# Kernel optimization log

Hardware: AMD Instinct MI355X
Metric: run time of the kernel (lower is better)

The kernel has to match this reference:

```python
import math
import jax, jax.numpy as jnp
from jax import lax
import numpy as np

D_MODEL = 1024
BATCH = 8
SEQ = 8192
DEPTH = 2

GRID_W = 64
CTX_LEN = 256
N_BRANCH = 3
BRANCH_W = 1024
Q_BLOCK = 128
EPS = 1e-6
ROPE_BASE = 10000.0
NEG_INF = -1e30

MLA_HEADS = 8
MLA_NOPE = 64
MLA_ROPE = 32
MLA_V = 128
MLA_Q_RANK = 384
MLA_KV_RANK = 256

DIFF_HEADS = 8
DIFF_HD = 64
DIFF_V = 2 * DIFF_HD

SWA_HEADS = 16
SWA_KV_HEADS = 4
SWA_GROUP = SWA_HEADS // SWA_KV_HEADS
SWA_HD = 64
WINDOW = 128

IN_SPLITS = (MLA_Q_RANK, MLA_KV_RANK, MLA_ROPE,
             DIFF_HEADS * 2 * DIFF_HD, DIFF_HEADS * 2 * DIFF_HD, DIFF_HEADS * DIFF_V,
             SWA_HEADS * SWA_HD, SWA_KV_HEADS * SWA_HD, SWA_KV_HEADS * SWA_HD,
             N_BRANCH * BRANCH_W, N_BRANCH * D_MODEL)
D_IN = sum(IN_SPLITS)


def rms_norm(x, g):
    xf = x.astype(jnp.float32)
    y = xf * lax.rsqrt(jnp.mean(xf * xf, axis=-1, keepdims=True) + EPS)
    return (y * g.astype(jnp.float32)).astype(x.dtype)


def split_cols(p):
    idx = np.cumsum(np.array(IN_SPLITS))[:-1].tolist()
    return jnp.split(p, idx, axis=-1)


def axial_rope_tables(row, col, rot_dim):
    n_freq = rot_dim // 4
    inv_freq = ROPE_BASE ** (-jnp.arange(n_freq, dtype=jnp.float32) / n_freq)
    ang = jnp.concatenate([row.astype(jnp.float32)[:, None] * inv_freq,
                           col.astype(jnp.float32)[:, None] * inv_freq], axis=-1)
    return jnp.cos(ang), jnp.sin(ang)


def apply_rope(x, cos, sin):
    half = x.shape[-1] // 2
    x1, x2 = x[..., :half], x[..., half:]
    cs = cos[:, None, :].astype(x.dtype)
    sn = sin[:, None, :].astype(x.dtype)
    return jnp.concatenate([x1 * cs - x2 * sn, x2 * cs + x1 * sn], axis=-1)


def sweep_query_blocks(fn, *qs):
    b, n = qs[0].shape[:2]
    nb = n // Q_BLOCK
    blocked = tuple(jnp.moveaxis(q.reshape(b, nb, Q_BLOCK, *q.shape[2:]), 1, 0) for q in qs)
    out = lax.map(lambda args: fn(*args), (jnp.arange(nb),) + blocked)
    out = jnp.moveaxis(out, 0, 1)
    return out.reshape(b, n, *out.shape[3:])


def dense_attend(q, k, v):
    s = jnp.einsum('bqhd,bkhd->bhqk', q * (q.shape[-1] ** -0.5), k)
    p = jax.nn.softmax(s.astype(jnp.float32), axis=-1).astype(v.dtype)
    return jnp.einsum('bhqk,bkhd->bqhd', p, v)


def diff_attend(q, k, v, lam):
    s = jnp.einsum('bqhmd,bkhmd->bhmqk', q * (DIFF_HD ** -0.5), k)
    p = jax.nn.softmax(s.astype(jnp.float32), axis=-1)
    a = (p[:, :, 0] - lam * p[:, :, 1]).astype(v.dtype)
    return jnp.einsum('bhqk,bkhd->bqhd', a, v)


def diff_post(o, subln, lam_init):
    b, n = o.shape[:2]
    return (rms_norm(o, subln) * (1.0 - lam_init)).reshape(b, n, DIFF_HEADS * DIFF_V)


def sink_softmax(sink, parts):
    b, h, g, q = parts[0].shape[:4]
    sk = jnp.broadcast_to(sink.astype(jnp.float32).reshape(1, h, g, 1, 1), (b, h, g, q, 1))
    p = jax.nn.softmax(jnp.concatenate([sk] + [s.astype(jnp.float32) for s in parts], axis=-1), axis=-1)
    out, off = [], 1
    for s in parts:
        out.append(p[..., off:off + s.shape[-1]])
        off += s.shape[-1]
    return out


def mla_heads(qc, kvc, kr, q_norm, w_uq, kv_norm, w_ukv, rope):
    b, n = qc.shape[:2]
    q = (rms_norm(qc, q_norm) @ w_uq).reshape(b, n, MLA_HEADS, MLA_NOPE + MLA_ROPE)
    kv = (rms_norm(kvc, kv_norm) @ w_ukv).reshape(b, n, MLA_HEADS, MLA_NOPE + MLA_V)
    q_nope, q_rot = q[..., :MLA_NOPE], q[..., MLA_NOPE:]
    k_nope, v = kv[..., :MLA_NOPE], kv[..., MLA_NOPE:]
    k_rot = kr[:, :, None, :]
    if rope is not None:
        q_rot = apply_rope(q_rot, *rope)
        k_rot = apply_rope(k_rot, *rope)
    k_rot = jnp.broadcast_to(k_rot, (b, n, MLA_HEADS, MLA_ROPE))
    return (jnp.concatenate([q_nope, q_rot], axis=-1), jnp.concatenate([k_nope, k_rot], axis=-1), v)


def diff_heads(q, k, v, rope):
    b, n = q.shape[:2]
    q = q.reshape(b, n, 2 * DIFF_HEADS, DIFF_HD)
    k = k.reshape(b, n, 2 * DIFF_HEADS, DIFF_HD)
    if rope is not None:
        q = apply_rope(q, *rope)
        k = apply_rope(k, *rope)
    return (q.reshape(b, n, DIFF_HEADS, 2, DIFF_HD), k.reshape(b, n, DIFF_HEADS, 2, DIFF_HD),
            v.reshape(b, n, DIFF_HEADS, DIFF_V))


def swa_heads(q, k, v, rope):
    b, n = q.shape[:2]
    q = q.reshape(b, n, SWA_HEADS, SWA_HD)
    k = k.reshape(b, n, SWA_KV_HEADS, SWA_HD)
    v = v.reshape(b, n, SWA_KV_HEADS, SWA_HD)
    if rope is not None:
        q = apply_rope(q, *rope)
        k = apply_rope(k, *rope)
    return q, k, v


def swa_latent(q, k, v, k_ctx, v_ctx, sink):
    b, n_seq = q.shape[:2]
    span = Q_BLOCK + 2 * WINDOW
    pad = ((0, 0), (WINDOW, WINDOW), (0, 0), (0, 0))
    kp, vp = jnp.pad(k, pad), jnp.pad(v, pad)

    def block(i, qb):
        start = i * Q_BLOCK
        kb = lax.dynamic_slice_in_dim(kp, start, span, axis=1)
        vb = lax.dynamic_slice_in_dim(vp, start, span, axis=1)
        qpos = start + jnp.arange(Q_BLOCK)
        kpos = start - WINDOW + jnp.arange(span)
        mask = (jnp.abs(qpos[:, None] - kpos[None, :]) <= WINDOW) & (kpos >= 0)[None, :] & (kpos < n_seq)[None, :]
        qg = qb.reshape(b, Q_BLOCK, SWA_KV_HEADS, SWA_GROUP, SWA_HD) * (SWA_HD ** -0.5)
        s_loc = jnp.where(mask, jnp.einsum('bqhgd,bkhd->bhgqk', qg, kb).astype(jnp.float32), NEG_INF)
        s_ctx = jnp.einsum('bqhgd,bkhd->bhgqk', qg, k_ctx)
        p_ctx, p_loc = sink_softmax(sink, (s_ctx, s_loc))
        o = (jnp.einsum('bhgqk,bkhd->bqhgd', p_ctx.astype(v.dtype), v_ctx)
             + jnp.einsum('bhgqk,bkhd->bqhgd', p_loc.astype(v.dtype), vb))
        return o.reshape(b, Q_BLOCK, SWA_HEADS * SWA_HD)

    return sweep_query_blocks(block, q)


def swa_context(q, k, v, sink):
    b, n = q.shape[:2]
    qg = q.reshape(b, n, SWA_KV_HEADS, SWA_GROUP, SWA_HD) * (SWA_HD ** -0.5)
    (p,) = sink_softmax(sink, (jnp.einsum('bqhgd,bkhd->bhgqk', qg, k),))
    o = jnp.einsum('bhgqk,bkhd->bqhgd', p.astype(v.dtype), v)
    return o.reshape(b, n, SWA_HEADS * SWA_HD)


def merge_branches(ys, z, gm, w_branch, w_out):
    terms = []
    for r, y in enumerate(ys):
        zr = z[..., r * BRANCH_W:(r + 1) * BRANCH_W]
        gr = gm[..., r * D_MODEL:(r + 1) * D_MODEL]
        terms.append(jax.nn.sigmoid(gr) * ((y * jax.nn.silu(zr)) @ w_branch[r]))
    return (terms[0] + terms[1] + terms[2]) @ w_out


def hybrid_layer(x, ctx, mod_lat, mod_ctx, rope_mla, rope_hd, norm_g, w_in,
                 mla_q_norm, mla_w_uq, mla_kv_norm, mla_w_ukv,
                 lam, lam_init, diff_subln, swa_sink, w_branch, w_out, need_ctx):
    shift, scale, gate = jnp.split(mod_lat[:, None, :], 3, axis=-1)
    shift_c, scale_c, gate_c = jnp.split(mod_ctx, 3, axis=-1)
    h_lat = rms_norm(x, norm_g) * (1.0 + scale) + shift
    h_ctx = rms_norm(ctx, norm_g) * (1.0 + scale_c) + shift_c
    qc_l, kvc_l, kr_l, dq_l, dk_l, dv_l, sq_l, sk_l, sv_l, z_l, gm_l = split_cols(h_lat @ w_in)
    qc_c, kvc_c, kr_c, dq_c, dk_c, dv_c, sq_c, sk_c, sv_c, z_c, gm_c = split_cols(h_ctx @ w_in)

    mq_l, mk_l, mv_l = mla_heads(qc_l, kvc_l, kr_l, mla_q_norm, mla_w_uq, mla_kv_norm, mla_w_ukv, rope_mla)
    mq_c, mk_c, mv_c = mla_heads(qc_c, kvc_c, kr_c, mla_q_norm, mla_w_uq, mla_kv_norm, mla_w_ukv, None)
    mk_all = jnp.concatenate([mk_c, mk_l], axis=1)
    mv_all = jnp.concatenate([mv_c, mv_l], axis=1)
    b, n = x.shape[:2]
    ya_l = sweep_query_blocks(lambda i, qb: dense_attend(qb, mk_all, mv_all), mq_l).reshape(b, n, BRANCH_W)

    dq_l, dk_l, dv_l = diff_heads(dq_l, dk_l, dv_l, rope_hd)
    dq_c, dk_c, dv_c = diff_heads(dq_c, dk_c, dv_c, None)
    dk_all = jnp.concatenate([dk_c, dk_l], axis=1)
    dv_all = jnp.concatenate([dv_c, dv_l], axis=1)
    yb_l = diff_post(sweep_query_blocks(lambda i, qb: diff_attend(qb, dk_all, dv_all, lam), dq_l),
                     diff_subln, lam_init)

    sq_l, sk_l, sv_l = swa_heads(sq_l, sk_l, sv_l, rope_hd)
    sq_c, sk_c, sv_c = swa_heads(sq_c, sk_c, sv_c, None)
    yc_l = swa_latent(sq_l, sk_l, sv_l, sk_c, sv_c, swa_sink)

    x = x + gate * merge_branches((ya_l, yb_l, yc_l), z_l, gm_l, w_branch, w_out)

    if need_ctx:
        bc, nc = ctx.shape[:2]
        ya_c = dense_attend(mq_c, mk_c, mv_c).reshape(bc, nc, BRANCH_W)
        yb_c = diff_post(diff_attend(dq_c, dk_c, dv_c, lam), diff_subln, lam_init)
        yc_c = swa_context(sq_c, sk_c, sv_c, swa_sink)
        ctx = ctx + gate_c * merge_branches((ya_c, yb_c, yc_c), z_c, gm_c, w_branch, w_out)
    return x, ctx


def setup_inputs(seed: int = 0) -> dict:
    key = jax.random.key(seed)
    ks = jax.random.split(key, 22)
    f32 = jnp.float32

    def nrm(k, shape, s):
        return jax.random.normal(k, shape, f32) * s

    L = DEPTH
    return {
        'x': nrm(ks[0], (BATCH, SEQ, D_MODEL), 1.0),
        'c': nrm(ks[1], (BATCH, D_MODEL), 1.0),
        'ctx': nrm(ks[2], (BATCH, CTX_LEN, D_MODEL), 1.0),
        'c_ctx': nrm(ks[3], (D_MODEL,), 1.0),
        'w_mod': nrm(ks[4], (L, D_MODEL, 3 * D_MODEL), D_MODEL ** -0.5),
        'b_mod': nrm(ks[5], (L, 3 * D_MODEL), 0.01),
        'norm_g': 1.0 + nrm(ks[6], (L, D_MODEL), 0.02),
        'w_in': nrm(ks[7], (L, D_MODEL, D_IN), D_MODEL ** -0.5),
        'mla_q_norm': 1.0 + nrm(ks[8], (L, MLA_Q_RANK), 0.02),
        'mla_w_uq': nrm(ks[9], (L, MLA_Q_RANK, MLA_HEADS * (MLA_NOPE + MLA_ROPE)), MLA_Q_RANK ** -0.5),
        'mla_kv_norm': 1.0 + nrm(ks[10], (L, MLA_KV_RANK), 0.02),
        'mla_w_ukv': nrm(ks[11], (L, MLA_KV_RANK, MLA_HEADS * (MLA_NOPE + MLA_V)), MLA_KV_RANK ** -0.5),
        'diff_lq1': nrm(ks[12], (L, DIFF_HD), 0.1),
        'diff_lk1': nrm(ks[13], (L, DIFF_HD), 0.1),
        'diff_lq2': nrm(ks[14], (L, DIFF_HD), 0.1),
        'diff_lk2': nrm(ks[15], (L, DIFF_HD), 0.1),
        'diff_subln': 1.0 + nrm(ks[16], (L, DIFF_V), 0.02),
        'swa_sink': nrm(ks[17], (L, SWA_HEADS), 0.5),
        'w_branch': nrm(ks[18], (L, N_BRANCH, BRANCH_W, D_MODEL), BRANCH_W ** -0.5),
        'w_out': nrm(ks[19], (L, D_MODEL, D_MODEL), D_MODEL ** -0.5),
        'final_norm': 1.0 + nrm(ks[20], (D_MODEL,), 0.02),
    }


def reference(x, c, ctx, c_ctx, w_mod, b_mod, norm_g, w_in, mla_q_norm, mla_w_uq, mla_kv_norm, mla_w_ukv,
              diff_lq1, diff_lk1, diff_lq2, diff_lk2, diff_subln, swa_sink, w_branch, w_out, final_norm):
    n_lat = x.shape[1]
    ROWS = n_lat // GRID_W
# ... rest of the reference not shown
```

## Files before the change

### kernel.hip

```cpp
#include <hip/hip_runtime.h>
#include <hip/hip_cooperative_groups.h>
#include <cstdio>
#include <cstdint>
namespace cg = cooperative_groups;

#define DI __device__ __forceinline__
#define LAS __attribute__((address_space(3)))
__device__ __forceinline__ int tid_l() { int t = threadIdx.x; asm volatile("" : "+v"(t)); return t; }
__device__ __forceinline__ int bid_l() { int b = blockIdx.x; asm volatile("" : "+s"(b)); return b; }
__device__ __forceinline__ int lnd(int x) { asm volatile("" : "+s"(x)); return x; }
__device__ __forceinline__ int grd_l() { int g = gridDim.x; asm volatile("" : "+s"(g)); return g; }
typedef unsigned short bf16_t;
typedef short bf16x8 __attribute__((ext_vector_type(8)));
typedef short s16x4 __attribute__((ext_vector_type(4)));
typedef float f32x4 __attribute__((ext_vector_type(4)));
typedef float f32x16 __attribute__((ext_vector_type(16)));
typedef unsigned u32x4 __attribute__((ext_vector_type(4)));
typedef unsigned u32x2 __attribute__((ext_vector_type(2)));

constexpr int DM = 1024, NBATCH = 8, SEQ = 8192, CTX = 256, RB = CTX + SEQ;
constexpr int GB = 2, NGRP = NBATCH / GB, R = GB * RB;
constexpr int NP = 11520;
constexpr int C_QC = 0, C_KVC = 384, C_KR = 640, C_DQ = 768, C_DK = 1792, C_DV = 2816, C_SQ = 3840, C_SK = 4864, C_SV = 5120, C_Z = 5376, C_GM = 8448;
constexpr int D_IN = 11424;
constexpr float EPS = 1e-6f, LOG2E = 1.4426950408889634f;
constexpr float QS64 = 0.125f * LOG2E, QS96 = 0.10206207261596575f * LOG2E;
constexpr float NEGBIG = -1e30f, THR = 8.0f;

constexpr size_t al256(size_t x) { return (x + 255) & ~(size_t)255; }
constexpr size_t WS_WIN = 1u << 20;
constexpr size_t WS_WUQ = al256(WS_WIN + (size_t)2 * NP * 1024 * 2);
constexpr size_t WS_WUKV = al256(WS_WUQ + (size_t)2 * 768 * 384 * 2);
constexpr size_t WS_WB = al256(WS_WUKV + (size_t)2 * 1536 * 256 * 2);
constexpr size_t WS_WO3 = al256(WS_WB + (size_t)2 * 3 * 1024 * 1024 * 2);
constexpr size_t WS_COSH = al256(WS_WO3 + (size_t)2 * 1024 * 3072 * 2);
constexpr size_t WS_SINH = al256(WS_COSH + (size_t)SEQ * 32 * 4);
constexpr size_t WS_COSM = al256(WS_SINH + (size_t)SEQ * 32 * 4);
constexpr size_t WS_SINM = al256(WS_COSM + (size_t)SEQ * 16 * 4);
constexpr size_t WS_MODP = al256(WS_SINM + (size_t)SEQ * 16 * 4);
constexpr size_t WS_MOD = al256(WS_MODP + (size_t)16 * 2 * 9 * 3072 * 4);
constexpr size_t WS_CTX = al256(WS_MOD + (size_t)2 * 9 * 3072 * 4);
constexpr size_t WS_H = al256(WS_CTX + (size_t)NBATCH * CTX * DM * 4);
constexpr size_t WS_P = al256(WS_H + (size_t)R * DM * 2);
constexpr size_t WS_AQ = al256(WS_P + (size_t)R * NP * 2);
constexpr size_t WS_AKV = al256(WS_AQ + (size_t)R * 384 * 2);
constexpr size_t WS_QM = al256(WS_AKV + (size_t)R * 256 * 2);
constexpr size_t WS_KM = al256(WS_QM + (size_t)R * 768 * 2);
constexpr size_t WS_VM = al256(WS_KM + (size_t)R * 768 * 2);
constexpr size_t WS_OD = al256(WS_VM + (size_t)R * 1024 * 2);
constexpr size_t WS_END = al256(WS_OD + (size_t)R * 2048 * 4);
static_assert(WS_END <= ((size_t)1 << 30), "workspace map exceeds 1 GiB");

constexpr int LDS_BYTES = 155648, XB_LDS_OFF = 155136;

DI unsigned pk2(float lo, float hi) { typedef float f2_t __attribute__((ext_vector_type(2))); typedef __bf16 b2_t __attribute__((ext_vector_type(2)));
    f2_t v = {lo, hi}; b2_t b = __builtin_convertvector(v, b2_t); return __builtin_bit_cast(unsigned, b); }
DI u32x4 pack8(f32x4 a, f32x4 b) { u32x4 w; w.x = pk2(a[0], a[1]); w.y = pk2(a[2], a[3]); w.z = pk2(b[0], b[1]); w.w = pk2(b[2], b[3]); return w; }
DI float bflo(unsigned w) { return __uint_as_float(w << 16); }
DI float bfhi(unsigned w) { return __uint_as_float(w & 0xffff0000u); }
DI float wave_sum(float v) {
#pragma unroll
    for (int o = 1; o < 64; o <<= 1) v += __shfl_xor(v, o);
    return v; }
DI float silu_f(float z) { return z * __builtin_amdgcn_rcpf(1.0f + __expf(-z)); }
DI float sigm_f(float z) { return __builtin_amdgcn_rcpf(1.0f + __expf(-z)); }
DI void rope8(f32x4& v0, f32x4& v1, const f32x4 cs, const f32x4 sn) {
    float a, b;
    a = v0[0]; b = v0[1]; v0[0] = a * cs[0] - b * sn[0]; v0[1] = b * cs[0] + a * sn[0];
    a = v0[2]; b = v0[3]; v0[2] = a * cs[1] - b * sn[1]; v0[3] = b * cs[1] + a * sn[1];
    a = v1[0]; b = v1[1]; v1[0] = a * cs[2] - b * sn[2]; v1[1] = b * cs[2] + a * sn[2];
    a = v1[2]; b = v1[3]; v1[2] = a * cs[3] - b * sn[3]; v1[3] = b * cs[3] + a * sn[3];
}
namespace pg8 {
#define PG8_LAS __attribute__((address_space(3)))
typedef unsigned short bf16_t;
typedef short bf16x8 __attribute__((ext_vector_type(8)));
typedef float f32x4 __attribute__((ext_vector_type(4)));
typedef unsigned u32x4 __attribute__((ext_vector_type(4)));
constexpr int BM = 256, BK = 64, HALF = 128, HTB = HALF * BK * 2  , STAGE_BYTES = 8 * HTB, NXCD = 8, WGM = 8;

__host__ __device__ __forceinline__ int lds_byte(int r, int c) { const int st = (r >> 4) * 2 + (c >> 5), rr = r & 15, cc = c & 31, ob = rr * 64 + cc * 2; return st * 1024 + (ob ^ (((ob >> 9) & 1) << 5)); }
__host__ __device__ __forceinline__ void stage_rc(int b, int& R, int& C) { const int st = b / 1024, sb = b % 1024, swz = sb ^ (((sb >> 9) & 1) << 5); R = (st >> 1) * 16 + swz / 64; C = (st & 1) * 32 + (swz % 64) / 2; }
__host__ __device__ __forceinline__ int perm32(int rho) { const int n = rho >> 4, i = rho & 15; return 8 * (i >> 2) + 4 * n + (i & 3); }

struct Unit { int pm, pn; };
struct Gemm { int K, lda, ldb; };
struct Order {
    int nM, nN, nwg, G, c; const char* A; const char* B; unsigned tA, tB; int pnblk; unsigned ablk; int skipctx;
    __device__ __forceinline__ void init(int M, int N, int G_, int c_, const void* A_, int lda, const void* B_, int ldb, int pnblk_, unsigned ablk_, int skipctx_ = 0) {
        skipctx = skipctx_; nM = M / BM; if (skipctx) nM -= nM / 33;
        nN = N / BM; nwg = nM * nN; G = G_; c = c_; A = (const char*)A_; B = (const char*)B_; tA = (unsigned)(BM * lda * 2); tB = (unsigned)(BM * ldb * 2); pnblk = pnblk_; ablk = ablk_; }
    __device__ __forceinline__ bool next(int i, Unit& u) const {
        const long L = (long)i * G + c; if (L >= nwg) return false;
        int wgid = (int)L; { const int q = nwg / NXCD, r = nwg % NXCD, xcd = wgid % NXCD, off = wgid / NXCD; wgid = (xcd < r ? xcd * (q + 1) : r * (q + 1) + (xcd - r) * q) + off; }
        const int nig = WGM * nN, gid = wgid / nig, fm = gid * WGM, gsz = (nM - fm) < WGM ? (nM - fm) : WGM;
        u.pm = fm + ((wgid % nig) % gsz); u.pn = (wgid % nig) / gsz; if (skipctx) u.pm += u.pm / 32 + 1; return true;
    }
    __device__ __forceinline__ const char* a_base(const Unit& u) const { return A + (size_t)u.pm * tA + (size_t)(u.pn / pnblk) * ablk; }
    __device__ __forceinline__ const char* b_base(const Unit& u) const { return B + (size_t)u.pn * tB; }
};

template <class Epi, class Sched, bool ALIGN_EPI = false, bool SP2 = false>
__device__ __forceinline__ void gemm_phase(PG8_LAS unsigned char* lds, const Gemm g, const Sched& S, const Epi& E) {
    const int tid = tid_l(), wid = __builtin_amdgcn_readfirstlane(tid >> 6), lane = tid & 63, wr = wid >> 2, wc = wid & 3, fr = lane & 15, fq = lane >> 4;
    const int K = g.K, nt = K / BK;
    unsigned voffA[2], voffB[2];
#pragma unroll
    for (int i = 0; i < 2; ++i) { int R, C; stage_rc(tid * 16 + i * 8192, R, C); const int Rb = Epi::PERM ? ((R & ~31) + perm32(R & 31)) : R;
        voffA[i] = (unsigned)(R * g.lda + C) * 2u; voffB[i] = (unsigned)(Rb * g.ldb + C) * 2u; }
    const size_t kstep = (size_t)(BK * 2);
    const size_t hstepA = (size_t)HALF * g.lda * 2, hstepB = (size_t)HALF * g.ldb * 2;
    const unsigned ldsw = (unsigned)wid * 1024u;
    const int aoff = lds_byte(wr * 64 + fr, fq * 8), boff = lds_byte(wc * 32 + fr, fq * 8);
#define PG8_SA(b, h) (((b) * 2 + (h)) * HTB)
#define PG8_SB(b, h) ((4 + (b) * 2 + (h)) * HTB)
#define PG8_STAGE(bufoff, gbase, voff) do { _Pragma("unroll") for (int _i = 0; _i < 2; ++_i) \
        __builtin_amdgcn_global_load_lds((const unsigned*)((const char*)(gbase) + (voff)[_i]), (PG8_LAS unsigned*)(lds + (bufoff) + ldsw + _i * 8192), 16, 0, 0); } while (0)
#define PG8_LDA(dst, b, h) do { _Pragma("unroll") for (int m = 0; m < 4; ++m) _Pragma("unroll") for (int k = 0; k < 2; ++k) dst[m][k] = *(const PG8_LAS bf16x8*)(lds + PG8_SA(b, h) + aoff + m * 2048 + k * 1024); } while (0)
#define PG8_LDB(dst, b, h) do { _Pragma("unroll") for (int n = 0; n < 2; ++n) _Pragma("unroll") for (int k = 0; k < 2; ++k) dst[n][k] = *(const PG8_LAS bf16x8*)(lds + PG8_SB(b, h) + boff + n * 2048 + k * 1024); } while (0)
#define PG8_MMA(ai, bj, At, Bt) do { __builtin_amdgcn_s_setprio(1); _Pragma("unroll") for (int m = 0; m < 4; ++m) _Pragma("unroll") for (int n = 0; n < 2; ++n) _Pragma("unroll") for (int k = 0; k < 2; ++k) \
        acc[ai][bj][m][n] = __builtin_amdgcn_mfma_f32_16x16x32_bf16(Bt[n][k], At[m][k], acc[ai][bj][m][n], 0, 0, 0); __builtin_amdgcn_s_setprio(0); } while (0)
#define PG8_WAIT_V(n) asm volatile("s_waitcnt vmcnt(" #n ")" ::: "memory")
#define PG8_WAIT_L(n) asm volatile("s_waitcnt lgkmcnt(" #n ")" ::: "memory")
#define PG8_BAR __builtin_amdgcn_s_barrier()
#define PG8_SCHED __builtin_amdgcn_sched_barrier(0)
    Unit cur, nxt; int ui = 0;
    if (!S.next(0, cur)) return;
    f32x4 acc[2][2][4][2];
#pragma unroll
    for (int a = 0; a < 2; ++a)
#pragma unroll
        for (int b = 0; b < 2; ++b)
#pragma unroll
// ... 26 lines not shown
            const char* a2 = last ? nA : cA + (size_t)(t + 2) * kstep; const char* b2 = last ? nB : cB + (size_t)(t + 2) * kstep;
            const char* a3 = a2 + kstep; const char* b3 = b2 + kstep;

            if constexpr (SP2) {
            PG8_LDB(B0, 0, 0); PG8_LDB(B1, 0, 1); PG8_SCHED; PG8_LDA(At, 0, 0); PG8_STAGE(PG8_SA(1, 1), a1 + hstepA, voffA);
            PG8_WAIT_V(8); PG8_WAIT_L(0); PG8_BAR; PG8_MMA(0, 0, At, B0); PG8_MMA(0, 1, At, B1); PG8_BAR; PG8_SCHED;
            PG8_LDA(At, 0, 1); PG8_STAGE(PG8_SB(0, 0), b2, voffB); PG8_STAGE(PG8_SB(0, 1), b2 + hstepB, voffB); PG8_STAGE(PG8_SA(0, 0), a2, voffA);
            PG8_WAIT_V(8); PG8_WAIT_L(0); PG8_BAR; PG8_MMA(1, 0, At, B0); PG8_MMA(1, 1, At, B1); PG8_BAR; PG8_SCHED;
            PG8_LDB(B0, 1, 0); PG8_LDB(B1, 1, 1); PG8_SCHED; PG8_LDA(At, 1, 0); PG8_STAGE(PG8_SA(0, 1), a2 + hstepA, voffA);
            PG8_WAIT_V(8); PG8_WAIT_L(0); PG8_BAR; PG8_MMA(0, 0, At, B0); PG8_MMA(0, 1, At, B1); PG8_BAR; PG8_SCHED;
            PG8_LDA(At, 1, 1); PG8_STAGE(PG8_SB(1, 0), b3, voffB); PG8_STAGE(PG8_SB(1, 1), b3 + hstepB, voffB); PG8_STAGE(PG8_SA(1, 0), a3, voffA);
            PG8_WAIT_V(8); PG8_WAIT_L(0); PG8_BAR; PG8_MMA(1, 0, At, B0); PG8_MMA(1, 1, At, B1); PG8_BAR; PG8_SCHED;
            } else {
            PG8_LDB(B0, 0, 0); PG8_SCHED; PG8_LDA(At, 0, 0); PG8_STAGE(PG8_SA(1, 1), a1 + hstepA, voffA);
            PG8_WAIT_L(8); PG8_BAR; PG8_WAIT_L(0); PG8_MMA(0, 0, At, B0); PG8_BAR; PG8_SCHED;
            PG8_LDB(B1, 0, 1); PG8_STAGE(PG8_SB(0, 0), b2, voffB);
            PG8_BAR; PG8_WAIT_L(0); PG8_MMA(0, 1, At, B1); PG8_BAR;
            PG8_LDA(At, 0, 1); PG8_STAGE(PG8_SA(0, 0), a2, voffA);
            PG8_BAR; PG8_WAIT_L(0); PG8_MMA(1, 0, At, B0); PG8_BAR; PG8_SCHED;
            PG8_STAGE(PG8_SB(0, 1), b2 + hstepB, voffB);
            PG8_WAIT_V(6); PG8_BAR; PG8_MMA(1, 1, At, B1); PG8_BAR;
            PG8_LDB(B0, 1, 0); PG8_SCHED; PG8_LDA(At, 1, 0); PG8_STAGE(PG8_SA(0, 1), a2 + hstepA, voffA);
            PG8_WAIT_L(8); PG8_BAR; PG8_WAIT_L(0); PG8_MMA(0, 0, At, B0); PG8_BAR; PG8_SCHED;
            PG8_LDB(B1, 1, 1); PG8_STAGE(PG8_SB(1, 0), b3, voffB);
            PG8_BAR; PG8_WAIT_L(0); PG8_MMA(0, 1, At, B1); PG8_BAR;
            PG8_LDA(At, 1, 1); PG8_STAGE(PG8_SA(1, 0), a3, voffA);
            PG8_BAR; PG8_WAIT_L(0); PG8_MMA(1, 0, At, B0); PG8_BAR; PG8_SCHED;
            PG8_STAGE(PG8_SB(1, 1), b3 + hstepB, voffB);
            PG8_WAIT_V(6); PG8_BAR; PG8_MMA(1, 1, At, B1); PG8_BAR;
            }
        }
        if constexpr (ALIGN_EPI) { if (wr == 0) PG8_BAR; }
        if constexpr (!Epi::AFTER_DRAIN) { E(acc, cur, wr, wc, fr, fq); }
        if (!has_next) break;
#pragma unroll
        for (int a = 0; a < 2; ++a)
#pragma unroll
            for (int b = 0; b < 2; ++b)
#pragma unroll
                for (int m = 0; m < 4; ++m)
#pragma unroll
                    for (int n = 0; n < 2; ++n) acc[a][b][m][n] = (f32x4){0.f, 0.f, 0.f, 0.f};
        cur = nxt; cA = nA; cB = nB; ++ui;
        if constexpr (ALIGN_EPI) { if (wr == 1) PG8_BAR; }
    }
    PG8_WAIT_V(0);
    if constexpr (!ALIGN_EPI) { if (wr == 0) PG8_BAR; }
    PG8_BAR;
    if constexpr (Epi::AFTER_DRAIN) { E.fused(acc, cur, wr, wc, fr, fq, lds, wid, lane); }
#undef PG8_SA
#undef PG8_SB
#undef PG8_STAGE
#undef PG8_LDA
#undef PG8_LDB
#undef PG8_MMA
#undef PG8_WAIT_V
#undef PG8_WAIT_L
#undef PG8_BAR
#undef PG8_SCHED
}
}
struct EpiIn {
    static constexpr bool PERM = true, AFTER_DRAIN = false;
    unsigned char* ws;
    DI void operator()(const f32x4 (&acc)[2][2][4][2], const pg8::Unit& u, int wr, int wc, int fr, int fq) const {
        bf16_t* P = (bf16_t*)(ws + WS_P); const float* cosH = (const float*)(ws + WS_COSH); const float* sinH = (const float*)(ws + WS_SINH); const float* cosM = (const float*)(ws + WS_COSM); const float* sinM = (const float*)(ws + WS_SINM);
        const int pn = u.pn; const bool ctxt = (u.pm % 33) == 0;
        int mode = 0; float sc = 1.f;
        if ((pn >= 3 && pn <= 10) || (pn >= 15 && pn <= 19)) mode = 1;
        if (pn == 2) mode = 2;
        if ((pn >= 3 && pn <= 6) || (pn >= 15 && pn <= 18)) sc = QS64;
        if (ctxt) mode = 0;
        const int rowt = u.pm * 256 + wr * 64 + fr, colb = pn * 256 + wc * 32 + 8 * fq;
#pragma unroll
        for (int ai = 0; ai < 2; ++ai)
#pragma unroll
            for (int m = 0; m < 4; ++m) {
                const int row = rowt + ai * 128 + m * 16; const int pos = (row % RB) - CTX;
                bf16_t* rowp = P + (size_t)row * NP;
#pragma unroll
                for (int bj = 0; bj < 2; ++bj) {
                    const int col0 = colb + bj * 128;
                    f32x4 v0 = acc[ai][bj][m][0], v1 = acc[ai][bj][m][1];
                    if (mode == 1) { const int p0 = (col0 & 63) >> 1; const f32x4 cs = *(const f32x4*)(cosH + (size_t)pos * 32 + p0), sn = *(const f32x4*)(sinH + (size_t)pos * 32 + p0); rope8(v0, v1, cs, sn); }
                    else if (mode == 2 && col0 >= C_KR && col0 < C_KR + 32) { const int p0 = (col0 - C_KR) >> 1; const f32x4 cs = *(const f32x4*)(cosM + (size_t)pos * 16 + p0), sn = *(const f32x4*)(sinM + (size_t)pos * 16 + p0); rope8(v0, v1, cs, sn); }
                    v0 = v0 * sc; v1 = v1 * sc;
                    *(u32x4*)(rowp + col0) = pack8(v0, v1);
                }
            }
    }
};
struct EpiQ {
    static constexpr bool PERM = true, AFTER_DRAIN = false;
    unsigned char* ws;
    DI void operator()(const f32x4 (&acc)[2][2][4][2], const pg8::Unit& u, int wr, int wc, int fr, int fq) const {
        bf16_t* QM = (bf16_t*)(ws + WS_QM); const float* cosM = (const float*)(ws + WS_COSM); const float* sinM = (const float*)(ws + WS_SINM);
        const bool ctxt = (u.pm % 33) == 0;
        const int rowt = u.pm * 256 + wr * 64 + fr, colb = u.pn * 256 + wc * 32 + 8 * fq;
#pragma unroll
        for (int ai = 0; ai < 2; ++ai)
#pragma unroll
            for (int m = 0; m < 4; ++m) {
                const int row = rowt + ai * 128 + m * 16; const int pos = (row % RB) - CTX;
#pragma unroll
                for (int bj = 0; bj < 2; ++bj) {
                    const int col0 = colb + bj * 128, within = col0 % 96;
                    f32x4 v0 = acc[ai][bj][m][0], v1 = acc[ai][bj][m][1];
                    if (!ctxt && within >= 64) { const int p0 = (within - 64) >> 1; const f32x4 cs = *(const f32x4*)(cosM + (size_t)pos * 16 + p0), sn = *(const f32x4*)(sinM + (size_t)pos * 16 + p0); rope8(v0, v1, cs, sn); }
                    v0 = v0 * QS96; v1 = v1 * QS96;
                    *(u32x4*)(QM + (size_t)row * 768 + col0) = pack8(v0, v1);
                }
                asm volatile("" ::: "memory");
            }
    }
};
struct EpiKV {
    static constexpr bool PERM = true, AFTER_DRAIN = false;
    unsigned char* ws;
    DI void operator()(const f32x4 (&acc)[2][2][4][2], const pg8::Unit& u, int wr, int wc, int fr, int fq) const {
        bf16_t* KM = (bf16_t*)(ws + WS_KM); bf16_t* VM = (bf16_t*)(ws + WS_VM);
        const int rowt = u.pm * 256 + wr * 64 + fr, colb = u.pn * 256 + wc * 32 + 8 * fq;
#pragma unroll
        for (int ai = 0; ai < 2; ++ai)
#pragma unroll
            for (int m = 0; m < 4; ++m) {
                const int row = rowt + ai * 128 + m * 16;
#pragma unroll
                for (int bj = 0; bj < 2; ++bj) {
                    const int col0 = colb + bj * 128;
                    bf16_t* dst = (col0 < 512) ? KM + (size_t)row * 768 + (col0 >> 6) * 96 + (col0 & 63) : VM + (size_t)row * 1024 + (col0 - 512);
                    *(u32x4*)dst = pack8(acc[ai][bj][m][0], acc[ai][bj][m][1]);
                }
                asm volatile("" ::: "memory");
            }
    }
};
template <bool DRYE> struct EpiBrT {
    static constexpr bool PERM = true, AFTER_DRAIN = false;
    unsigned char* ws;
    DI void operator()(const f32x4 (&acc)[2][2][4][2], const pg8::Unit& u, int wr, int wc, int fr, int fq) const {
        bf16_t* P = (bf16_t*)(ws + WS_P);
        unsigned chk = 0u;
        const int rowt = u.pm * 256 + wr * 64 + fr, colb = u.pn * 256 + wc * 32 + 8 * fq;
#pragma unroll
        for (int ai = 0; ai < 2; ++ai)
#pragma unroll
            for (int m = 0; m < 4; ++m) {
                const int row = rowt + ai * 128 + m * 16;
#pragma unroll
                for (int bj = 0; bj < 2; ++bj) {
                    bf16_t* p = P + (size_t)row * NP + C_GM + colb + bj * 128;
                    const u32x4 g = *(const u32x4*)p;
                    f32x4 v0 = acc[ai][bj][m][0], v1 = acc[ai][bj][m][1];
                    v0[0] *= sigm_f(bflo(g.x)); v0[1] *= sigm_f(bfhi(g.x)); v0[2] *= sigm_f(bflo(g.y)); v0[3] *= sigm_f(bfhi(g.y));
                    v1[0] *= sigm_f(bflo(g.z)); v1[1] *= sigm_f(bfhi(g.z)); v1[2] *= sigm_f(bflo(g.w)); v1[3] *= sigm_f(bfhi(g.w));
                    { const u32x4 w_ = pack8(v0, v1); if (!DRYE) *(u32x4*)p = w_; else chk ^= w_.x ^ w_.y ^ w_.z ^ w_.w; }
                }
            }
        if (DRYE && chk == 0x12345678u) *(unsigned*)P = chk;
    }
};
template <bool DRYE> struct EpiOutT {
    static constexpr bool PERM = true, AFTER_DRAIN = false;
    int l, g; const float* xsrc; float* xdst; const float* ctxsrc; unsigned char* ws;
    DI void operator()(const f32x4 (&acc)[2][2][4][2], const pg8::Unit& u, int wr, int wc, int fr, int fq) const {
        float* ctxdst = (float*)(ws + WS_CTX); const float* mod = (const float*)(ws + WS_MOD) + (size_t)l * 9 * 3072;
        const int pmb = u.pm % 33, b = g * GB + u.pm / 33; const bool ctxt = pmb == 0;
        if (ctxt && l != 0) return;
        const float* gate = mod + (size_t)(ctxt ? 8 : b) * 3072 + 2048;
        const int colb = u.pn * 256 + wc * 32 + 8 * fq;
#pragma unroll
        for (int ai = 0; ai < 2; ++ai)
#pragma unroll
            for (int m = 0; m < 4; ++m) {
                const int j = pmb * 256 + ai * 128 + wr * 64 + m * 16 + fr;
                const size_t idx = ctxt ? ((size_t)b * CTX + j) * DM : ((size_t)b * SEQ + (j - CTX)) * DM;
                const float* s = (ctxt ? ctxsrc : xsrc) + idx; float* d = (ctxt ? ctxdst : xdst) + idx;
#pragma unroll
                for (int bj = 0; bj < 2; ++bj) {
                    const int col0 = colb + bj * 128;
                    const f32x4 g0 = *(const f32x4*)(gate + col0), g1 = *(const f32x4*)(gate + col0 + 4);
                    const f32x4 x0 = *(const f32x4*)(s + col0), x1 = *(const f32x4*)(s + col0 + 4);
                    if (!DRYE || x0[0] == 12345.678f) { *(f32x4*)(d + col0) = x0 + g0 * acc[ai][bj][m][0];
                    *(f32x4*)(d + col0 + 4) = x1 + g1 * acc[ai][bj][m][1]; }
                }
            }
    }
};

#define MFMA32(a, b, c) __builtin_amdgcn_mfma_f32_32x32x16_bf16((a), (b), (c), 0, 0, 0)
DI s16x4 tr16(const LAS unsigned char* p) { typedef short v4i16_t __attribute__((ext_vector_type(4))); return __builtin_bit_cast(s16x4, __builtin_amdgcn_ds_read_tr16_b64_v4i16((LAS v4i16_t*)p)); }
constexpr int AT_KOFF = 0, AT_KBUFMAX = 13312, AT_VOFF = 3 * AT_KBUFMAX, AT_VBUFMAX = 20480, AT_SOFF = AT_VOFF + 3 * AT_VBUFMAX, AT_QOFF = AT_SOFF + 1024;
static_assert(AT_QOFF + 8 * 6144 <= LDS_BYTES, "attention LDS map");
#ifndef AT_NOPF
#define AT_NOPF 1
#endif
#ifndef AT_IGLP
#define AT_IGLP -1
#endif
#ifndef AT_QLMIN
#define AT_QLMIN 64
#endif
#ifndef AT_PVKS
#define AT_PVKS 1
#endif
#ifndef AT_SGB
#define AT_SGB 0
#endif
#ifndef AT_PV8
#define AT_PV8 1
#endif
#ifndef AT_NOSBAR
#define AT_NOSBAR 1
#endif
// ... 459 lines not shown
    return b;
}
__device__ __forceinline__ void xcd_barrier_complete(unsigned* bar, unsigned x, unsigned& nloc, unsigned& nx) {
    const unsigned G = gridDim.x * gridDim.y * gridDim.z;
    unsigned sum, cnt, mine, sp = 0u;
    for (;;) {
        sum = 0u; cnt = 0u; mine = 0u;
#pragma unroll
        for (unsigned j = 0; j < 16; ++j) { const unsigned c = xb_ld(&bar[XB_XCNT(j)]); sum += c; cnt += (c > 0u) ? 1u : 0u; mine = (j == x) ? c : mine; }
        if (sum == G) break;
        __builtin_amdgcn_s_sleep(1);
        if ((++sp & 255u) == 0u) { if (xb_ld(&bar[XB_TMO])) break; if (sp > XB_SPIN_CAP) { atomicAdd(&bar[XB_TMO], 1u); break; } }
    }
    nloc = mine > 0u ? mine : 1u; nx = cnt > 0u ? cnt : 1u;
}

__device__ __forceinline__ void xcd_barrier(const XcdBarrier& b) {
    asm volatile("s_waitcnt vmcnt(0)" ::: "memory");
    __syncthreads();
    if (threadIdx.x == 0) {
        unsigned* bar = b.bar;
        __builtin_amdgcn_s_waitcnt(0);
        unsigned nloc = b.st[0], nx = b.st[1];
        if (nloc == 0u) { xcd_barrier_complete(bar, b.x, nloc, nx); b.st[0] = nloc; b.st[1] = nx; }
        const unsigned old = xb_add(&bar[XB_XSUB(b.x)], 1u);
        const unsigned gen = old / nloc;
        if (old + 1u == (gen + 1u) * nloc) {
            __builtin_amdgcn_fence(__ATOMIC_RELEASE, "agent");
            asm volatile("s_waitcnt vmcnt(0)" ::: "memory");
            const unsigned og = xb_add(&bar[XB_TOP], 1u);
            const unsigned tg = og / nx;
            if (og + 1u == (tg + 1u) * nx) xb_add(&bar[XB_TOPGEN], 1u);
            else XB_SPIN(xb_ld(&bar[XB_TOPGEN]) == tg, bar);
            __builtin_amdgcn_fence(__ATOMIC_ACQUIRE, "agent");
            xb_add(&bar[XB_XGEN(b.x)], 1u);
            asm volatile("s_waitcnt vmcnt(0)" ::: "memory");
        } else {
            XB_SPIN(xb_ld(&bar[XB_XGEN(b.x)]) == gen, bar);
            __builtin_amdgcn_fence(__ATOMIC_ACQUIRE, "agent");
            asm volatile("s_waitcnt vmcnt(0)" ::: "memory");
        }
    }
    __syncthreads();
}


__global__ void __launch_bounds__(512, 2) hybrid_fwd(Args a_unused) {
    extern __shared__ __attribute__((aligned(16))) unsigned char lds_raw[];
    LAS unsigned char* lds = (LAS unsigned char*)lds_raw;
    cg::grid_group grid = cg::this_grid();
    { volatile LAS unsigned* xst = (volatile LAS unsigned*)(lds + XB_LDS_OFF);
      if (threadIdx.x < 2) xst[threadIdx.x] = 0u;
      __syncthreads();
      (void)xcd_barrier_post((unsigned*)(args_ptr()->ws), xst); }
#define GSYNC() do { XcdBarrier b_; b_.bar = (unsigned*)(args_ptr()->ws); b_.x = xb_xcc_id(); b_.st = (volatile LAS unsigned*)(lds + XB_LDS_OFF); xcd_barrier(b_); } while (0)
#ifndef NO_PRO
    prologue(args_ptr(), lds);
#ifdef PROBE_PRO
    __syncthreads(); prologue(args_ptr(), lds);
#endif
#endif
    grid.sync();
    mod_finalize(args_ptr());
    GSYNC();
    for (int l = 0; l < 2; ++l) {
        for (int g = 0; g < NGRP; ++g) {
            ph_norm_mod(args_ptr(), lnd(l), lnd(g));
#ifdef PROBE_R1
            GSYNC(); ph_norm_mod(args_ptr(), lnd(l), lnd(g));
#endif
            GSYNC();
#ifndef NO_GEMM
            {
                unsigned char* ws = args_ptr()->ws; const int G = grd_l(), bx = bid_l();
                pg8::Gemm gm{1024, 1024, 1024}; pg8::Order S; S.init(R, NP, G, bx, ws + WS_H, 1024, (bf16_t*)(ws + WS_WIN) + (size_t)l * NP * 1024, 1024, 1 << 20, 0);
                EpiIn E{ws};
                pg8::gemm_phase<EpiIn, pg8::Order, true, true>(lds, gm, S, E);
#ifdef PROBE_G1
                __syncthreads(); pg8::gemm_phase<EpiIn, pg8::Order, true, true>(lds, gm, S, E);
#endif
            }
#endif
            GSYNC();
            ph_mla_norm(args_ptr());
#ifdef PROBE_R1
            GSYNC(); ph_mla_norm(args_ptr());
#endif
            GSYNC();
#ifndef NO_GEMM2
            {
                unsigned char* ws = args_ptr()->ws; const int G = grd_l(), bx = bid_l();
                pg8::Gemm gq{384, 384, 384}; pg8::Order Sq; Sq.init(R, 768, G, bx, ws + WS_AQ, 384, (bf16_t*)(ws + WS_WUQ) + (size_t)l * 768 * 384, 384, 1 << 20, 0);
                EpiQ Eq{ws};
#ifndef NO_GQ
                pg8::gemm_phase<EpiQ, pg8::Order, true, true>(lds, gq, Sq, Eq);
#ifdef PROBE_G2
                __syncthreads(); pg8::gemm_phase<EpiQ, pg8::Order, true, true>(lds, gq, Sq, Eq);
#endif
#endif
            }
            {
                unsigned char* ws = args_ptr()->ws; const int G = grd_l(), bx = bid_l();
                pg8::Gemm gk{256, 256, 256}; pg8::Order Sk; Sk.init(R, 1536, G, bx, ws + WS_AKV, 256, (bf16_t*)(ws + WS_WUKV) + (size_t)l * 1536 * 256, 256, 1 << 20, 0);
                EpiKV Ek{ws};
#ifndef NO_GK
                pg8::gemm_phase<EpiKV, pg8::Order, true, true>(lds, gk, Sk, Ek);
#ifdef PROBE_G2
                __syncthreads(); pg8::gemm_phase<EpiKV, pg8::Order, true, true>(lds, gk, Sk, Ek);
#endif
#endif
            }
#endif
            GSYNC();
#ifndef NO_ATT
#ifdef PROBE_ATT
            ph_attention<true>(args_ptr(), lnd(l), lds);
            GSYNC();
#endif
            ph_attention<false>(args_ptr(), lnd(l), lds);
#endif
            GSYNC();
#ifdef PROBE_R2
            ph_diff_post<true>(args_ptr(), lnd(l)); GSYNC();
#endif
            ph_diff_post<false>(args_ptr(), lnd(l));
            GSYNC();
#ifndef NO_BR
            {
                unsigned char* ws = args_ptr()->ws; const int G = grd_l(), bx = bid_l();
                pg8::Gemm gb{1024, NP, 1024}; pg8::Order S; S.init(R, 3072, G, bx, (bf16_t*)(ws + WS_P) + C_Z, NP, (bf16_t*)(ws + WS_WB) + (size_t)l * 3 * 1024 * 1024, 1024, 4, 1024 * 2, l != 0);
#ifdef PROBE_BR
                { EpiBrT<true> Ed{ws}; pg8::gemm_phase<EpiBrT<true>, pg8::Order, true, true>(lds, gb, S, Ed); __syncthreads(); }
#endif
                EpiBrT<false> E{ws};
                pg8::gemm_phase<EpiBrT<false>, pg8::Order, true, true>(lds, gb, S, E);
            }
#endif
            GSYNC();
#ifndef NO_OUT
            {
                ArgsP ap = args_ptr(); unsigned char* ws = ap->ws; const int G = grd_l(), bx = bid_l();
                pg8::Gemm go{3072, NP, 3072}; pg8::Order S; S.init(R, 1024, G, bx, (bf16_t*)(ws + WS_P) + C_GM, NP, (bf16_t*)(ws + WS_WO3) + (size_t)l * 1024 * 3072, 3072, 1 << 20, 0, l != 0);
#ifdef PROBE_OUT
                { EpiOutT<true> Ed{l, g, (l == 0) ? ap->in[I_X] : (const float*)ap->out, ap->out, ap->in[I_CTX], ws}; pg8::gemm_phase<EpiOutT<true>, pg8::Order, true, true>(lds, go, S, Ed); __syncthreads(); }
#endif
                EpiOutT<false> E{l, g, (l == 0) ? ap->in[I_X] : (const float*)ap->out, ap->out, ap->in[I_CTX], ws};
                pg8::gemm_phase<EpiOutT<false>, pg8::Order, true, true>(lds, go, S, E);
            }
#endif
        }
        GSYNC();
    }
#ifdef PROBE_R2
    ph_final_norm<true>(args_ptr()); GSYNC();
#endif
    ph_final_norm<false>(args_ptr());
}

extern "C" void kernel_launch(void* const* d_in, const int* in_sizes, int n_in, void* d_out, int out_size, void* d_ws, size_t ws_size, hipStream_t stream) {
    static int grid = 0;
    if (grid == 0) {
        if (n_in != 21 || ws_size < WS_END) { fprintf(stderr, "kernel_launch: expected 21 inputs and >= %zu bytes of workspace (got %d, %zu)\n", (size_t)WS_END, n_in, ws_size); grid = -1; return; }
        int dev = 0, cus = 0, per_cu = 0;
        (void)hipGetDevice(&dev); (void)hipDeviceGetAttribute(&cus, hipDeviceAttributeMultiprocessorCount, dev);
        if (hipFuncSetAttribute((const void*)hybrid_fwd, hipFuncAttributeMaxDynamicSharedMemorySize, LDS_BYTES) != hipSuccess) fprintf(stderr, "kernel_launch: hipFuncSetAttribute failed\n");
        if (hipOccupancyMaxActiveBlocksPerMultiprocessor(&per_cu, (const void*)hybrid_fwd, 512, LDS_BYTES) != hipSuccess || per_cu < 1) { per_cu = 1; (void)hipGetLastError(); }
        if (cus <= 0) cus = 256;
        grid = cus * per_cu;
    }
    if (grid < 0) return;
    Args a{};
    for (int i = 0; i < 21; ++i) a.in[i] = (const float*)d_in[i];
    a.out = (float*)d_out; a.ws = (unsigned char*)d_ws;
    (void)hipMemsetAsync(d_ws, 0, 16384, stream);
    void* args[] = {&a};
    hipError_t e = hipLaunchCooperativeKernel((const void*)hybrid_fwd, dim3(grid), dim3(512), args, LDS_BYTES, stream);
    if (e != hipSuccess) fprintf(stderr, "kernel_launch: cooperative launch failed: %s (grid %d)\n", hipGetErrorString(e), grid);
}
```

Before: 18.93 ms.

## Fold MLA latent RMSNorm into input-projection and up-projection GEMM epilogues

Removes the separate MLA latent-normalisation phase and one grid-wide sync. The input-projection epilogue now writes per-row partial sums of squares for the q and kv latent columns and copies the roped k-rope slice into each KM head. The Q and KV up-projection GEMMs read the un-normalised latents straight from P and apply the rsqrt scale in their epilogues. This depends on the norm gains being pre-folded into the up-projection weights. It also changes rounding, because the bf16 latents are no longer normalised before the matmul.

```diff
diff --git a/kernel.hip b/kernel.hip
--- a/kernel.hip
+++ b/kernel.hip
@@ -49,6 +49,7 @@
 constexpr size_t WS_VM = al256(WS_KM + (size_t)R * 768 * 2);
 constexpr size_t WS_OD = al256(WS_VM + (size_t)R * 1024 * 2);
 constexpr size_t WS_END = al256(WS_OD + (size_t)R * 2048 * 4);
+constexpr size_t WS_PART = WS_AQ;
 static_assert(WS_END <= ((size_t)1 << 30), "workspace map exceeds 1 GiB");
 
 constexpr int LDS_BYTES = 155648, XB_LDS_OFF = 155136;
@@ -241,10 +242,22 @@
                 for (int bj = 0; bj < 2; ++bj) {
                     const int col0 = colb + bj * 128;
                     f32x4 v0 = acc[ai][bj][m][0], v1 = acc[ai][bj][m][1];
+                    if (pn <= 2) {
+                        float s8 = (v0[0] * v0[0] + v0[1] * v0[1]) + (v0[2] * v0[2] + v0[3] * v0[3]) + (v1[0] * v1[0] + v1[1] * v1[1]) + (v1[2] * v1[2] + v1[3] * v1[3]);
+                        s8 += __shfl_xor(s8, 16); s8 += __shfl_xor(s8, 32);
+                        const int slice = pn * 8 + bj * 4 + wc;
+                        if (fq == 0 && slice < 20) ((float*)(ws + WS_PART))[(size_t)row * 20 + slice] = s8;
+                    }
                     if (mode == 1) { const int p0 = (col0 & 63) >> 1; const f32x4 cs = *(const f32x4*)(cosH + (size_t)pos * 32 + p0), sn = *(const f32x4*)(sinH + (size_t)pos * 32 + p0); rope8(v0, v1, cs, sn); }
                     else if (mode == 2 && col0 >= C_KR && col0 < C_KR + 32) { const int p0 = (col0 - C_KR) >> 1; const f32x4 cs = *(const f32x4*)(cosM + (size_t)pos * 16 + p0), sn = *(const f32x4*)(sinM + (size_t)pos * 16 + p0); rope8(v0, v1, cs, sn); }
                     v0 = v0 * sc; v1 = v1 * sc;
-                    *(u32x4*)(rowp + col0) = pack8(v0, v1);
+                    const u32x4 w8 = pack8(v0, v1);
+                    *(u32x4*)(rowp + col0) = w8;
+                    if (pn == 2 && col0 >= C_KR && col0 < C_KR + 32) {
+                        bf16_t* km = (bf16_t*)(ws + WS_KM) + (size_t)row * 768 + 64 + (col0 - C_KR);
+#pragma unroll
+                        for (int h = 0; h < 8; ++h) *(u32x4*)(km + h * 96) = w8;
+                    }
                 }
             }
     }
@@ -261,12 +274,15 @@
 #pragma unroll
             for (int m = 0; m < 4; ++m) {
                 const int row = rowt + ai * 128 + m * 16; const int pos = (row % RB) - CTX;
+                const float* pr = (const float*)(ws + WS_PART) + (size_t)row * 20;
+                const f32x4 q0 = *(const f32x4*)pr, q1 = *(const f32x4*)(pr + 4), q2 = *(const f32x4*)(pr + 8);
+                const float rq = QS96 / sqrtf((((q0[0] + q0[1]) + (q0[2] + q0[3])) + ((q1[0] + q1[1]) + (q1[2] + q1[3])) + ((q2[0] + q2[1]) + (q2[2] + q2[3]))) * (1.0f / 384.0f) + EPS);
 #pragma unroll
                 for (int bj = 0; bj < 2; ++bj) {
                     const int col0 = colb + bj * 128, within = col0 % 96;
                     f32x4 v0 = acc[ai][bj][m][0], v1 = acc[ai][bj][m][1];
                     if (!ctxt && within >= 64) { const int p0 = (within - 64) >> 1; const f32x4 cs = *(const f32x4*)(cosM + (size_t)pos * 16 + p0), sn = *(const f32x4*)(sinM + (size_t)pos * 16 + p0); rope8(v0, v1, cs, sn); }
-                    v0 = v0 * QS96; v1 = v1 * QS96;
+                    v0 = v0 * rq; v1 = v1 * rq;
                     *(u32x4*)(QM + (size_t)row * 768 + col0) = pack8(v0, v1);
                 }
                 asm volatile("" ::: "memory");
@@ -284,11 +300,14 @@
 #pragma unroll
             for (int m = 0; m < 4; ++m) {
                 const int row = rowt + ai * 128 + m * 16;
+                const float* pr = (const float*)(ws + WS_PART) + (size_t)row * 20 + 12;
+                const f32x4 k0 = *(const f32x4*)pr, k1 = *(const f32x4*)(pr + 4);
+                const float rkv = 1.0f / sqrtf((((k0[0] + k0[1]) + (k0[2] + k0[3])) + ((k1[0] + k1[1]) + (k1[2] + k1[3]))) * (1.0f / 256.0f) + EPS);
 #pragma unroll
                 for (int bj = 0; bj < 2; ++bj) {
                     const int col0 = colb + bj * 128;
                     bf16_t* dst = (col0 < 512) ? KM + (size_t)row * 768 + (col0 >> 6) * 96 + (col0 & 63) : VM + (size_t)row * 1024 + (col0 - 512);
-                    *(u32x4*)dst = pack8(acc[ai][bj][m][0], acc[ai][bj][m][1]);
+                    *(u32x4*)dst = pack8(acc[ai][bj][m][0] * rkv, acc[ai][bj][m][1] * rkv);
                 }
                 asm volatile("" ::: "memory");
             }
@@ -914,15 +933,10 @@
             }
 #endif
             GSYNC();
-            ph_mla_norm(args_ptr());
-#ifdef PROBE_R1
-            GSYNC(); ph_mla_norm(args_ptr());
-#endif
-            GSYNC();
 #ifndef NO_GEMM2
             {
                 unsigned char* ws = args_ptr()->ws; const int G = grd_l(), bx = bid_l();
-                pg8::Gemm gq{384, 384, 384}; pg8::Order Sq; Sq.init(R, 768, G, bx, ws + WS_AQ, 384, (bf16_t*)(ws + WS_WUQ) + (size_t)l * 768 * 384, 384, 1 << 20, 0);
+                pg8::Gemm gq{384, NP, 384}; pg8::Order Sq; Sq.init(R, 768, G, bx, (bf16_t*)(ws + WS_P) + C_QC, NP, (bf16_t*)(ws + WS_WUQ) + (size_t)l * 768 * 384, 384, 1 << 20, 0);
                 EpiQ Eq{ws};
 #ifndef NO_GQ
                 pg8::gemm_phase<EpiQ, pg8::Order, true, true>(lds, gq, Sq, Eq);
@@ -933,7 +947,7 @@
             }
             {
                 unsigned char* ws = args_ptr()->ws; const int G = grd_l(), bx = bid_l();
-                pg8::Gemm gk{256, 256, 256}; pg8::Order Sk; Sk.init(R, 1536, G, bx, ws + WS_AKV, 256, (bf16_t*)(ws + WS_WUKV) + (size_t)l * 1536 * 256, 256, 1 << 20, 0);
+                pg8::Gemm gk{256, NP, 256}; pg8::Order Sk; Sk.init(R, 1536, G, bx, (bf16_t*)(ws + WS_P) + C_KVC, NP, (bf16_t*)(ws + WS_WUKV) + (size_t)l * 1536 * 256, 256, 1 << 20, 0);
                 EpiKV Ek{ws};
 #ifndef NO_GK
                 pg8::gemm_phase<EpiKV, pg8::Order, true, true>(lds, gk, Sk, Ek);
```

Measured after the change: 18.86 ms. About the same (-0.3%).
